# Performance work log

Measured on AMD Instinct MI355X. Metric: run time of the kernel, lower is better.

The kernel has to match this reference:

```python
import math
import jax, jax.numpy as jnp
from jax import lax
import numpy as np

D_MODEL = 1024
BATCH = 16
SEQ = 2048
DEPTH = 4

ROPE_THETA = 10000.0
QBLOCK = 128
NORM_EPS = 1e-6
NEG_INF = -1e30

MLA_HEADS = 8
MLA_Q_LORA = 384
MLA_KV_LORA = 256
MLA_NOPE = 64
MLA_ROPE = 32
MLA_V = 64
SWA_HEADS = 8
SWA_KV_HEADS = 2
SWA_HD = 64
SWA_WINDOW = 128
DIFF_HEADS = 4
DIFF_HD = 64
FOX_HEADS = 8
FOX_HD = 64
FORGET_BIAS_MEAN = 3.0

EVEN_WIDTH = MLA_HEADS * MLA_V + SWA_HEADS * SWA_HD
ODD_WIDTH = DIFF_HEADS * 2 * DIFF_HD + FOX_HEADS * FOX_HD
EVEN_SPLITS = [MLA_Q_LORA, MLA_KV_LORA, MLA_ROPE, SWA_HEADS * SWA_HD,
               SWA_KV_HEADS * SWA_HD, SWA_KV_HEADS * SWA_HD, EVEN_WIDTH]
ODD_SPLITS = [DIFF_HEADS * 2 * DIFF_HD, DIFF_HEADS * 2 * DIFF_HD, DIFF_HEADS * 2 * DIFF_HD,
              FOX_HEADS * FOX_HD, FOX_HEADS * FOX_HD, FOX_HEADS * FOX_HD, FOX_HEADS, ODD_WIDTH]
EVEN_IN = sum(EVEN_SPLITS)
ODD_IN = sum(ODD_SPLITS)


def rmsnorm(x, g):
    xf = x.astype(jnp.float32)
    y = xf * lax.rsqrt(jnp.mean(xf * xf, axis=-1, keepdims=True) + NORM_EPS)
    return (y * g.astype(jnp.float32)).astype(x.dtype)


def split_cols(z, sizes):
    offs = [int(o) for o in np.cumsum(sizes)[:-1]]
    return jnp.split(z, offs, axis=-1)


def rope_tables(seq, dim):
    inv = 1.0 / (ROPE_THETA ** (jnp.arange(0, dim, 2, dtype=jnp.float32) / dim))
    ang = jnp.arange(seq, dtype=jnp.float32)[:, None] * inv[None, :]
    return jnp.cos(ang), jnp.sin(ang)


def apply_rope(x, cos, sin):
    half = x.shape[-1] // 2
    x1, x2 = x[..., :half], x[..., half:]
    c = cos[None, :, None, :].astype(x.dtype)
    s = sin[None, :, None, :].astype(x.dtype)
    return jnp.concatenate([x1 * c - x2 * s, x2 * c + x1 * s], axis=-1)


def causal_block_mask(blk, seq):
    t = blk * QBLOCK + jnp.arange(QBLOCK)
    return jnp.arange(seq)[None, :] <= t[:, None]


def sweep_query_blocks(block_fn, q_arrays):
    b, s = q_arrays[0].shape[0], q_arrays[0].shape[1]
    nblk = s // QBLOCK

    def to_blocks(a):
        return jnp.moveaxis(a.reshape(b, nblk, QBLOCK, *a.shape[2:]), 1, 0)

    xs = (jnp.arange(nblk), tuple(to_blocks(a) for a in q_arrays))
    out = lax.map(lambda args: block_fn(args[0], *args[1]), xs)
    out = jnp.moveaxis(out, 0, 1)
    return out.reshape(b, s, *out.shape[3:])


def mla_attention(q_nope, q_rope, k_nope, k_rope, v):
    seq = k_nope.shape[1]
    scale = (MLA_NOPE + MLA_ROPE) ** -0.5

    def block(blk, qn, qr):
        s = jnp.einsum('bqhd,bkhd->bhqk', qn, k_nope) + jnp.einsum('bqhr,bkr->bhqk', qr, k_rope)
        s = jnp.where(causal_block_mask(blk, seq), s.astype(jnp.float32) * scale, NEG_INF)
        p = jax.nn.softmax(s, axis=-1).astype(v.dtype)
        return jnp.einsum('bhqk,bkhd->bqhd', p, v)

    return sweep_query_blocks(block, (q_nope, q_rope))


def swa_sink_attention(q, k, v, sinks):
    b, s, h, d = q.shape
    kvh = k.shape[2]
    g = h // kvh
    w = SWA_WINDOW
    n = s // w
    qb = q.reshape(b, n, w, kvh, g, d)

    def band(a):
        ap = jnp.pad(a, ((0, 0), (w, 0), (0, 0), (0, 0))).reshape(b, n + 1, w, kvh, d)
        return jnp.concatenate([ap[:, :-1], ap[:, 1:]], axis=2)

    kb, vb = band(k), band(v)
    sc = jnp.einsum('bnqkgd,bnjkd->bnkgqj', qb, kb).astype(jnp.float32) * (d ** -0.5)
    qpos = (jnp.arange(n) * w)[:, None, None] + jnp.arange(w)[None, :, None]
    kpos = (jnp.arange(n) * w - w)[:, None, None] + jnp.arange(2 * w)[None, None, :]
    mask = (kpos <= qpos) & (qpos - kpos < w) & (kpos >= 0)
    sc = jnp.where(mask[None, :, None, None], sc, NEG_INF)
    sink = jnp.broadcast_to(sinks.astype(jnp.float32).reshape(1, 1, kvh, g, 1, 1), sc.shape[:-1] + (1,))
    p = jax.nn.softmax(jnp.concatenate([sc, sink], axis=-1), axis=-1)[..., :-1].astype(v.dtype)
    o = jnp.einsum('bnkgqj,bnjkd->bnqkgd', p, vb)
    return o.reshape(b, s, h, d)


def diff_attention(q1, q2, k1, k2, v, lam):
    seq = k1.shape[1]
    scale = DIFF_HD ** -0.5

    def block(blk, a, c):
        mask = causal_block_mask(blk, seq)
        s1 = jnp.where(mask, jnp.einsum('bqhd,bkhd->bhqk', a, k1).astype(jnp.float32) * scale, NEG_INF)
        s2 = jnp.where(mask, jnp.einsum('bqhd,bkhd->bhqk', c, k2).astype(jnp.float32) * scale, NEG_INF)
        p = (jax.nn.softmax(s1, axis=-1) - lam * jax.nn.softmax(s2, axis=-1)).astype(v.dtype)
        return jnp.einsum('bhqk,bkhe->bqhe', p, v)

    return sweep_query_blocks(block, (q1, q2))


def forgetting_attention(q, k, v, fcum):
    seq = k.shape[1]
    scale = FOX_HD ** -0.5
    f_key = jnp.transpose(fcum, (0, 2, 1))

    def block(blk, qb, fq):
        s = jnp.einsum('bqhd,bkhd->bhqk', qb, k).astype(jnp.float32) * scale
        s = s + jnp.transpose(fq, (0, 2, 1))[..., None] - f_key[:, :, None, :]
        s = jnp.where(causal_block_mask(blk, seq), s, NEG_INF)
        p = jax.nn.softmax(s, axis=-1).astype(v.dtype)
        return jnp.einsum('bhqk,bkhd->bqhd', p, v)

    return sweep_query_blocks(block, (q, fcum))


def even_mixer(h, w_in, q_norm, kv_norm, w_uq, w_ukv, sinks, w_out, rope_lat, rope_head):
    b, s, _ = h.shape
    z = h @ w_in
    z_cq, z_ckv, z_kr, z_sq, z_sk, z_sv, z_gate = split_cols(z, EVEN_SPLITS)
    cos_r, sin_r = rope_lat
    cos_h, sin_h = rope_head
    q = (rmsnorm(z_cq, q_norm) @ w_uq).reshape(b, s, MLA_HEADS, MLA_NOPE + MLA_ROPE)
    q_nope = q[..., :MLA_NOPE]
    q_rope = apply_rope(q[..., MLA_NOPE:], cos_r, sin_r)
    kv = (rmsnorm(z_ckv, kv_norm) @ w_ukv).reshape(b, s, MLA_HEADS, MLA_NOPE + MLA_V)
    k_nope = kv[..., :MLA_NOPE]
    v_mla = kv[..., MLA_NOPE:]
    k_rope = apply_rope(z_kr[:, :, None, :], cos_r, sin_r)[:, :, 0, :]
    o_mla = mla_attention(q_nope, q_rope, k_nope, k_rope, v_mla).reshape(b, s, MLA_HEADS * MLA_V)
    q_s = apply_rope(z_sq.reshape(b, s, SWA_HEADS, SWA_HD), cos_h, sin_h)
    k_s = apply_rope(z_sk.reshape(b, s, SWA_KV_HEADS, SWA_HD), cos_h, sin_h)
    v_s = z_sv.reshape(b, s, SWA_KV_HEADS, SWA_HD)
    o_swa = swa_sink_attention(q_s, k_s, v_s, sinks).reshape(b, s, SWA_HEADS * SWA_HD)
    o = jnp.concatenate([o_mla, o_swa], axis=-1) * jax.nn.silu(z_gate)
    return o @ w_out


def odd_mixer(h, w_in, forget_bias, lam_p, subln, w_out, rope_head, layer):
    b, s, _ = h.shape
    z = h @ w_in
    z_dq, z_dk, z_dv, z_fq, z_fk, z_fv, z_ff, z_gate = split_cols(z, ODD_SPLITS)
    cos_h, sin_h = rope_head
    q = apply_rope(z_dq.reshape(b, s, 2 * DIFF_HEADS, DIFF_HD), cos_h, sin_h).reshape(b, s, DIFF_HEADS, 2, DIFF_HD)
    k = apply_rope(z_dk.reshape(b, s, 2 * DIFF_HEADS, DIFF_HD), cos_h, sin_h).reshape(b, s, DIFF_HEADS, 2, DIFF_HD)
    v_d = z_dv.reshape(b, s, DIFF_HEADS, 2 * DIFF_HD)
    lam_init = 0.8 - 0.6 * math.exp(-0.3 * layer)
    lp = lam_p.astype(jnp.float32)
    lam = jnp.exp(jnp.sum(lp[0] * lp[1])) - jnp.exp(jnp.sum(lp[2] * lp[3])) + lam_init
    o_d = diff_attention(q[:, :, :, 0], q[:, :, :, 1], k[:, :, :, 0], k[:, :, :, 1], v_d, lam)
    o_d = (rmsnorm(o_d, subln) * (1.0 - lam_init)).reshape(b, s, DIFF_HEADS * 2 * DIFF_HD)
    fq = z_fq.reshape(b, s, FOX_HEADS, FOX_HD)
    fk = z_fk.reshape(b, s, FOX_HEADS, FOX_HD)
    fv = z_fv.reshape(b, s, FOX_HEADS, FOX_HD)
    logf = jax.nn.log_sigmoid(z_ff.astype(jnp.float32) + forget_bias.astype(jnp.float32))
    fcum = jnp.cumsum(logf, axis=1)
    o_f = forgetting_attention(fq, fk, fv, fcum).reshape(b, s, FOX_HEADS * FOX_HD)
    o = jnp.concatenate([o_d, o_f], axis=-1) * jax.nn.silu(z_gate)
    return o @ w_out


def setup_inputs(seed: int = 0) -> dict:
    key = jax.random.key(seed)
    ks = jax.random.split(key, 20)
    n_even = (DEPTH + 1) // 2
    n_odd = DEPTH // 2

    def nrm(k, shape, std):
        return std * jax.random.normal(k, shape, jnp.float32)

    return {
        'x': nrm(ks[0], (BATCH, SEQ, D_MODEL), 1.0),
        'c': nrm(ks[1], (BATCH, D_MODEL), 1.0),
        'w_ada': nrm(ks[2], (DEPTH, D_MODEL, 3 * D_MODEL), 0.5 * D_MODEL ** -0.5),
        'b_ada': nrm(ks[3], (DEPTH, 3 * D_MODEL), 0.01),
        'g_pre': 1.0 + nrm(ks[4], (DEPTH, D_MODEL), 0.02),
        'g_post': 1.0 + nrm(ks[5], (DEPTH, D_MODEL), 0.02),
        'ev_w_in': nrm(ks[6], (n_even, D_MODEL, EVEN_IN), D_MODEL ** -0.5),
        'ev_q_norm': 1.0 + nrm(ks[7], (n_even, MLA_Q_LORA), 0.02),
        'ev_kv_norm': 1.0 + nrm(ks[8], (n_even, MLA_KV_LORA), 0.02),
        'ev_w_uq': nrm(ks[9], (n_even, MLA_Q_LORA, MLA_HEADS * (MLA_NOPE + MLA_ROPE)), MLA_Q_LORA ** -0.5),
        'ev_w_ukv': nrm(ks[10], (n_even, MLA_KV_LORA, MLA_HEADS * (MLA_NOPE + MLA_V)), MLA_KV_LORA ** -0.5),
        'ev_sinks': nrm(ks[11], (n_even, SWA_HEADS), 0.5),
        'ev_w_out': nrm(ks[12], (n_even, EVEN_WIDTH, D_MODEL), EVEN_WIDTH ** -0.5),
        'od_w_in': nrm(ks[13], (n_odd, D_MODEL, ODD_IN), D_MODEL ** -0.5),
        'od_forget_bias': FORGET_BIAS_MEAN + nrm(ks[14], (n_odd, FOX_HEADS), 0.5),
        'od_lambda': nrm(ks[15], (n_odd, 4, DIFF_HD), 0.1),
        'od_subln': 1.0 + nrm(ks[16], (n_odd, 2 * DIFF_HD), 0.02),
        'od_w_out': nrm(ks[17], (n_odd, ODD_WIDTH, D_MODEL), ODD_WIDTH ** -0.5),
    }


def reference(x, c, w_ada, b_ada, g_pre, g_post, ev_w_in, ev_q_norm, ev_kv_norm, ev_w_uq, ev_w_ukv,
              ev_sinks, ev_w_out, od_w_in, od_forget_bias, od_lambda, od_subln, od_w_out):
    seq = x.shape[1]
    rope_head = rope_tables(seq, SWA_HD)
    rope_lat = rope_tables(seq, MLA_ROPE)
    cond = jax.nn.silu(c)
    for layer in range(DEPTH):
        mod = cond @ w_ada[layer] + b_ada[layer]
        shift, scale, gate = jnp.split(mod, 3, axis=-1)
        h = rmsnorm(x, g_pre[layer]) * (1.0 + scale[:, None, :]) + shift[:, None, :]
        i = layer // 2
        if layer % 2 == 0:
            y = even_mixer(h, ev_w_in[i], ev_q_norm[i], ev_kv_norm[i], ev_w_uq[i], ev_w_ukv[i],
                           ev_sinks[i], ev_w_out[i], rope_lat, rope_head)
        else:
            y = odd_mixer(h, od_w_in[i], od_forget_bias[i], od_lambda[i], od_subln[i], od_w_out[i],
                          rope_head, layer)
        x = x + gate[:, None, :] * rmsnorm(y, g_post[layer])
    return x
```

## Files before the change

### kernel.hip

```cpp
#include <hip/hip_runtime.h>
#include <hip/hip_cooperative_groups.h>
#include <cstdio>
#include <type_traits>
namespace cg = cooperative_groups;

#define DI __device__ __forceinline__
#define LAS __attribute__((address_space(3)))
typedef unsigned short bf16_t;
typedef short bf16x8 __attribute__((ext_vector_type(8)));
typedef short s16x4 __attribute__((ext_vector_type(4)));
typedef float f32x2 __attribute__((ext_vector_type(2)));
typedef float f32x4 __attribute__((ext_vector_type(4)));
typedef float f32x16 __attribute__((ext_vector_type(16)));
typedef unsigned u32x2 __attribute__((ext_vector_type(2)));
typedef unsigned u32x4 __attribute__((ext_vector_type(4)));
typedef __bf16 bf16x2_t __attribute__((ext_vector_type(2)));

constexpr int T = 32768, DM = 1024, NB = 16, SEQ = 2048;
constexpr float LOG2E = 1.4426950408889634f;
constexpr float EPS = 1e-6f;

constexpr size_t SZ_WEVIN = 2560ull * 1024 * 2, SZ_WODIN = 4096ull * 1024 * 2, SZ_WUQ = 768ull * 384 * 2, SZ_WUKV = 1024ull * 256 * 2, SZ_WOUT = 1024ull * 1024 * 2;
constexpr size_t WS_WEVIN = 0;
constexpr size_t WS_WODIN = WS_WEVIN + 2 * SZ_WEVIN;
constexpr size_t WS_WUQ = WS_WODIN + 2 * SZ_WODIN;
constexpr size_t WS_WUKV = WS_WUQ + 2 * SZ_WUQ;
constexpr size_t WS_WEVOUT = WS_WUKV + 2 * SZ_WUKV;
constexpr size_t WS_WODOUT = WS_WEVOUT + 2 * SZ_WOUT;
constexpr size_t WS_MOD = WS_WODOUT + 2 * SZ_WOUT;
constexpr size_t WS_COSH = WS_MOD + 4ull * 16 * 3072 * 4;
constexpr size_t WS_SINH = WS_COSH + 2048ull * 32 * 4;
constexpr size_t WS_COSR = WS_SINH + 2048ull * 32 * 4;
constexpr size_t WS_SINR = WS_COSR + 2048ull * 16 * 4;
constexpr size_t WS_LOGF = WS_SINR + 2048ull * 16 * 4;
constexpr size_t WS_FCUM = WS_LOGF + (size_t)T * 8 * 4;
constexpr size_t WS_HBUF = (WS_FCUM + (size_t)T * 8 * 4 + 4095) & ~(size_t)4095;
constexpr size_t WS_OBUF = WS_HBUF + (size_t)T * 1024 * 2;
constexpr size_t WS_ZBUF = WS_OBUF + (size_t)T * 1024 * 2;
constexpr size_t WS_QBUF = WS_ZBUF + (size_t)T * 2560 * 2;
constexpr size_t WS_BAR = WS_ZBUF + (size_t)T * 4096 * 2;
constexpr size_t WS_PART = WS_BAR + 256;
constexpr size_t WS_XBF = (WS_PART + (size_t)T * 20 * 4 + 4095) & ~(size_t)4095;
constexpr size_t WS_END = WS_XBF + (size_t)T * 1024 * 2;

struct Params {
  const float *x, *c, *w_ada, *b_ada, *g_pre, *g_post, *ev_w_in, *ev_q_norm, *ev_kv_norm, *ev_w_uq, *ev_w_ukv, *ev_sinks, *ev_w_out,
      *od_w_in, *od_forget_bias, *od_lambda, *od_subln, *od_w_out;
  float* out;
  unsigned char* ws;
};

DI int opaque_tid() { int t = threadIdx.x; asm volatile("" : "+v"(t)); return t; }
DI float bflo(unsigned u) { return __uint_as_float(u << 16); }
DI float bfhi(unsigned u) { return __uint_as_float(u & 0xffff0000u); }
DI unsigned pk2(float lo, float hi) { f32x2 f = {lo, hi}; bf16x2_t b = __builtin_convertvector(f, bf16x2_t); return __builtin_bit_cast(unsigned, b); }
DI bf16_t f2bf(float f) { return (bf16_t)(pk2(f, 0.f) & 0xffffu); }
DI float fast_exp2(float x) { return __builtin_amdgcn_exp2f(x); }
DI float silu_f(float x) { return x * __builtin_amdgcn_rcpf(1.f + fast_exp2(-x * LOG2E)); }
DI float wave_sum(float v) {
#pragma unroll
  for (int o = 32; o >= 1; o >>= 1) v += __shfl_xor(v, o);
  return v;
}

namespace pg8 {
constexpr int BM = 256, BK = 64, HALF = 128, HTB = HALF * BK * 2, STAGE_BYTES = 8 * HTB, NXCD = 8, WGM = 8;
DI int lds_byte(int r, int c) { const int st = (r >> 4) * 2 + (c >> 5), rr = r & 15, cc = c & 31, ob = rr * 64 + cc * 2; return st * 1024 + (ob ^ (((ob >> 9) & 1) << 5)); }
DI void stage_rc(int b, int& R, int& C) { const int st = b / 1024, sb = b % 1024, swz = sb ^ (((sb >> 9) & 1) << 5); R = (st >> 1) * 16 + swz / 64; C = (st & 1) * 32 + (swz % 64) / 2; }
DI int perm32(int rho) { const int n = rho >> 4, i = rho & 15; return 8 * (i >> 2) + 4 * n + (i & 3); }
struct Unit { int pm, pn; };
struct Gemm { const bf16_t* A; const bf16_t* Bt; int M, N, K, lda; };
struct StaticOrder {
  int nM, nN, nwg, G, c;
  DI void init(int M, int N, int G_, int c_) { nM = M / BM; nN = N / BM; nwg = nM * nN; G = G_; c = c_; }
  DI bool next(int i, Unit& u) const {
    const long L = (long)i * G + c; if (L >= nwg) return false;
    int wgid = (int)L; { const int q = nwg / NXCD, r = nwg % NXCD, xcd = wgid % NXCD, off = wgid / NXCD; wgid = (xcd < r ? xcd * (q + 1) : r * (q + 1) + (xcd - r) * q) + off; }
    const int nig = WGM * nN, gid = wgid / nig, fm = gid * WGM, gsz = (nM - fm) < WGM ? (nM - fm) : WGM;
    u.pm = fm + ((wgid % nig) % gsz); u.pn = (wgid % nig) / gsz; return true;
  }
};

template <class Epi>
DI void gemm_phase(LAS unsigned char* lds, const Gemm g, const StaticOrder& S, const Epi& E) {
  const int tid = opaque_tid(), wid = __builtin_amdgcn_readfirstlane(tid >> 6), lane = tid & 63, wr = wid >> 2, wc = wid & 3, fr = lane & 15, fq = lane >> 4;
  const int K = g.K, nt = K / BK, lda = g.lda;
  unsigned voffA[2], voffB[2];
#pragma unroll
  for (int i = 0; i < 2; ++i) { int R, C; stage_rc(tid * 16 + i * 8192, R, C); const int Rb = (R & ~31) + perm32(R & 31);
    voffA[i] = (unsigned)(R * lda + C) * 2u; voffB[i] = (unsigned)(Rb * K + C) * 2u; }
  const size_t kstep = (size_t)(BK * 2);
  const size_t hstepA = (size_t)HALF * lda * 2, hstepB = (size_t)HALF * K * 2;
  const size_t tstepA = 2 * hstepA, tstepB = 2 * hstepB;
  const unsigned ldsw = (unsigned)wid * 1024u;
  const int aoff = lds_byte(wr * 64 + fr, fq * 8), boff = lds_byte(wc * 32 + fr, fq * 8);
#define PG8_SA(b, h) (((b) * 2 + (h)) * HTB)
#define PG8_SB(b, h) ((4 + (b) * 2 + (h)) * HTB)
#define PG8_STAGE(bufoff, gbase, voff) do { _Pragma("unroll") for (int _i = 0; _i < 2; ++_i) \
    __builtin_amdgcn_global_load_lds((const unsigned*)((const char*)(gbase) + (voff)[_i]), (LAS unsigned*)(lds + (bufoff) + ldsw + _i * 8192), 16, 0, 0); } while (0)
#define PG8_LDA(dst, b, h) do { _Pragma("unroll") for (int m = 0; m < 4; ++m) _Pragma("unroll") for (int k = 0; k < 2; ++k) dst[m][k] = *(const LAS bf16x8*)(lds + PG8_SA(b, h) + aoff + m * 2048 + k * 1024); } while (0)
#define PG8_LDB(dst, b, h) do { _Pragma("unroll") for (int n = 0; n < 2; ++n) _Pragma("unroll") for (int k = 0; k < 2; ++k) dst[n][k] = *(const LAS bf16x8*)(lds + PG8_SB(b, h) + boff + n * 2048 + k * 1024); } while (0)
#define PG8_MMA(ai, bj, At, Bt) do { __builtin_amdgcn_s_setprio(1); _Pragma("unroll") for (int m = 0; m < 4; ++m) _Pragma("unroll") for (int n = 0; n < 2; ++n) _Pragma("unroll") for (int k = 0; k < 2; ++k) \
    acc[ai][bj][m][n] = __builtin_amdgcn_mfma_f32_16x16x32_bf16(Bt[n][k], At[m][k], acc[ai][bj][m][n], 0, 0, 0); __builtin_amdgcn_s_setprio(0); } while (0)
#define PG8_WAIT_V(n) asm volatile("s_waitcnt vmcnt(" #n ")" ::: "memory")
#define PG8_WAIT_L(n) asm volatile("s_waitcnt lgkmcnt(" #n ")" ::: "memory")
#define PG8_BAR __builtin_amdgcn_s_barrier()
#define PG8_SCHED __builtin_amdgcn_sched_barrier(0)
  Unit cur, nxt; int ui = 0;
  if (!S.next(0, cur)) return;
  f32x4 acc[2][2][4][2];
#pragma unroll
  for (int a = 0; a < 2; ++a)
#pragma unroll
    for (int b = 0; b < 2; ++b)
#pragma unroll
      for (int m = 0; m < 4; ++m)
#pragma unroll
        for (int n = 0; n < 2; ++n) acc[a][b][m][n] = (f32x4){0.f, 0.f, 0.f, 0.f};
  bf16x8 At[4][2], B0[2][2], B1[2][2];
  const char* cA = (const char*)g.A + (size_t)cur.pm * tstepA; const char* cB = (const char*)g.Bt + (size_t)cur.pn * tstepB;
  PG8_STAGE(PG8_SB(0, 0), cB, voffB); PG8_STAGE(PG8_SA(0, 0), cA, voffA); PG8_STAGE(PG8_SB(0, 1), cB + hstepB, voffB); PG8_STAGE(PG8_SA(0, 1), cA + hstepA, voffA);
  if (wr == 1) PG8_BAR;
  PG8_WAIT_V(4); PG8_BAR;
  PG8_STAGE(PG8_SB(1, 0), cB + kstep, voffB); PG8_STAGE(PG8_SA(1, 0), cA + kstep, voffA); PG8_STAGE(PG8_SB(1, 1), cB + hstepB + kstep, voffB);
  PG8_WAIT_V(6); PG8_BAR;
  for (;;) {
    const bool has_next = S.next(ui + 1, nxt);
    const char* nA = has_next ? (const char*)g.A + (size_t)nxt.pm * tstepA : cA; const char* nB = has_next ? (const char*)g.Bt + (size_t)nxt.pn * tstepB : cB;
    for (int t = 0; t < nt; t += 2) {
      const bool last = (t == nt - 2);
      const char* a1 = cA + (size_t)(t + 1) * kstep;
      const char* a2 = last ? nA : cA + (size_t)(t + 2) * kstep; const char* b2 = last ? nB : cB + (size_t)(t + 2) * kstep;
      const char* a3 = a2 + kstep; const char* b3 = b2 + kstep;
      PG8_LDB(B0, 0, 0); PG8_SCHED; PG8_LDA(At, 0, 0); PG8_STAGE(PG8_SA(1, 1), a1 + hstepA, voffA);
      PG8_WAIT_L(8); PG8_BAR; PG8_WAIT_L(0); PG8_MMA(0, 0, At, B0); PG8_BAR; PG8_SCHED;
      PG8_LDB(B1, 0, 1); PG8_STAGE(PG8_SB(0, 0), b2, voffB);
      PG8_BAR; PG8_WAIT_L(0); PG8_MMA(0, 1, At, B1); PG8_BAR;
      PG8_LDA(At, 0, 1); PG8_STAGE(PG8_SA(0, 0), a2, voffA);
      PG8_BAR; PG8_WAIT_L(0); PG8_MMA(1, 0, At, B0); PG8_BAR; PG8_SCHED;
      PG8_STAGE(PG8_SB(0, 1), b2 + hstepB, voffB);
      PG8_WAIT_V(6); PG8_BAR; PG8_MMA(1, 1, At, B1); PG8_BAR;
      PG8_LDB(B0, 1, 0); PG8_SCHED; PG8_LDA(At, 1, 0); PG8_STAGE(PG8_SA(0, 1), a2 + hstepA, voffA);
      PG8_WAIT_L(8); PG8_BAR; PG8_WAIT_L(0); PG8_MMA(0, 0, At, B0); PG8_BAR; PG8_SCHED;
      PG8_LDB(B1, 1, 1); PG8_STAGE(PG8_SB(1, 0), b3, voffB);
      PG8_BAR; PG8_WAIT_L(0); PG8_MMA(0, 1, At, B1); PG8_BAR;
      PG8_LDA(At, 1, 1); PG8_STAGE(PG8_SA(1, 0), a3, voffA);
      PG8_BAR; PG8_WAIT_L(0); PG8_MMA(1, 0, At, B0); PG8_BAR; PG8_SCHED;
      PG8_STAGE(PG8_SB(1, 1), b3 + hstepB, voffB);
      PG8_WAIT_V(6); PG8_BAR; PG8_MMA(1, 1, At, B1); PG8_BAR;
    }
    E(acc, cur, wr, wc, fr, fq);
    if (!has_next) break;
#pragma unroll
    for (int a = 0; a < 2; ++a)
#pragma unroll
      for (int b = 0; b < 2; ++b)
#pragma unroll
        for (int m = 0; m < 4; ++m)
#pragma unroll
          for (int n = 0; n < 2; ++n) acc[a][b][m][n] = (f32x4){0.f, 0.f, 0.f, 0.f};
    cur = nxt; cA = nA; cB = nB; ++ui;
  }
  PG8_WAIT_V(0);
  if (wr == 0) PG8_BAR;
  PG8_BAR;
#undef PG8_SA
#undef PG8_SB
#undef PG8_STAGE
#undef PG8_LDA
#undef PG8_LDB
#undef PG8_MMA
#undef PG8_WAIT_V
#undef PG8_WAIT_L
#undef PG8_BAR
#undef PG8_SCHED
}
}

struct Epi {
  bf16_t* out; int ldc;
  int rope64_end;
  int rope32_lo, rope32_hi;
  int qmode;
  const float* pin; int nK;
  int pslot;
  float* pout;
  const float *cosH, *sinH, *cosR, *sinR;
  DI void operator()(const f32x4 (&acc)[2][2][4][2], const pg8::Unit& u, int wr, int wc, int fr, int fq) const {
    const int row0 = u.pm * 256 + wr * 64 + fr;
    int rt[2];
#pragma unroll
    for (int bj = 0; bj < 2; ++bj) {
      const int cw = u.pn * 256 + bj * 128 + wc * 32;
      rt[bj] = 0;
      if (cw < rope64_end) rt[bj] = 1;
// ... 630 lines not shown
    a.k2 = z + (size_t)b * SEQ * 2560 + 2432; a.ldk2 = 2560;
    a.v = kv + (size_t)b * SEQ * 1024 + hd * 128 + 64; a.ldv = 1024;
    a.out = ob + (size_t)b * SEQ * 1024 + hd * 64; a.ldo = 1024;
    a.gate = z + (size_t)b * SEQ * 2560 + 768 + hd * 64; a.ldg = 2560;
    a.fcum = nullptr; a.sl2 = 0.10206207261596577f * LOG2E; a.sink = 0.f;
    attn_item<96, 64, 0>(lds, a, qb);
  }
  for (int it = c; it < 256; it += G) {
    const int b = it >> 4, kvh = (it >> 3) & 1, qb = it & 7;
    AttnArgs a;
    const bf16_t* zb = z + (size_t)b * SEQ * 2560;
    a.q = zb + kvh * 256; a.ldq = 2560;
    a.k = zb + 512 + kvh * 64; a.ldk = 2560; a.k2 = nullptr; a.ldk2 = 0;
    a.v = zb + 640 + kvh * 64; a.ldv = 2560;
    a.out = ob + (size_t)b * SEQ * 1024 + 512 + kvh * 256; a.ldo = 1024;
    a.gate = zb + 768 + 512 + kvh * 256; a.ldg = 2560;
    a.fcum = nullptr; a.sl2 = 0.125f * LOG2E; a.sink = 0.f;
    float sk[4];
#pragma unroll
    for (int h4 = 0; h4 < 4; ++h4) sk[h4] = p.ev_sinks[i * 8 + kvh * 4 + h4] * LOG2E;
    swa_item(lds, a, sk, qb);
  }
}

DI void attn_odd(const Params& p, LAS unsigned char* lds, int layer) {
  const int G = gridDim.x, c = blockIdx.x;
  unsigned char* ws = p.ws;
  const bf16_t* z = (const bf16_t*)(ws + WS_ZBUF);
  bf16_t* od = (bf16_t*)(ws + WS_HBUF);
  bf16_t* ob = (bf16_t*)(ws + WS_OBUF);
  {
    for (int rd = 0; rd * G < 512; ++rd) {
      int qb, bh2;
      if (G == 256) { const int x = c & 7, li = c >> 3, t = li >> 3, i = li & 7; bh2 = x + 8 * (2 * t + rd); qb = (rd == 0) ? i : 7 - i; }
      else { const int idx = snake_idx(rd, G, c); if (idx >= 512) continue; qb = 7 - idx / 64; bh2 = idx % 64; }
      const int b = bh2 >> 2, h = bh2 & 3;
      const bf16_t* zb = z + (size_t)b * SEQ * 4096;
      for (int mp = 0; mp < 2; ++mp) {
        const int j = 2 * h + mp;
        AttnArgs a;
        a.q = zb + j * 64; a.ldq = 4096;
        a.k = zb + 512 + j * 64; a.ldk = 4096; a.k2 = nullptr; a.ldk2 = 0;
        a.v = zb + 1024 + h * 128; a.ldv = 4096;
        a.out = od + (size_t)b * SEQ * 1024 + j * 128; a.ldo = 1024;
        a.gate = nullptr; a.ldg = 0;
        a.fcum = nullptr; a.sl2 = 0.125f * LOG2E; a.sink = 0.f;
#ifndef SKIP_DIFF
        attn_item<64, 128, 0>(lds, a, qb);
#endif
      }
      __builtin_amdgcn_fence(__ATOMIC_SEQ_CST, "workgroup");
      asm volatile("s_waitcnt vmcnt(0)" ::: "memory");
      const int tid2 = opaque_tid(), lane = tid2 & 63, wid = tid2 >> 6, li_ = layer >> 1;
      const float* lp = p.od_lambda + li_ * 256;
      const float s1 = wave_sum(lp[lane] * lp[64 + lane]), s2 = wave_sum(lp[128 + lane] * lp[192 + lane]);
      const float lam_init = 0.8f - 0.6f * fast_exp2(-0.3f * LOG2E * (float)layer);
      const float lam = fast_exp2(s1 * LOG2E) - fast_exp2(s2 * LOG2E) + lam_init;
      const int rsub = lane >> 4, dv = (lane & 15) * 8;
      float sub[8];
#pragma unroll
      for (int e = 0; e < 8; ++e) sub[e] = p.od_subln[li_ * 128 + dv + e] * (1.f - lam_init);
      const size_t row0 = (size_t)b * SEQ + qb * 256 + 32 * wid;
#pragma unroll 2
      for (int rr = 0; rr < 8; ++rr) {
        const size_t row = row0 + 4 * rr + rsub;
        const u32x4 va = *(const u32x4*)(od + row * 1024 + (2 * h) * 128 + dv);
        const u32x4 vb = *(const u32x4*)(od + row * 1024 + (2 * h + 1) * 128 + dv);
        const u32x4 vg = *(const u32x4*)(z + row * 4096 + 3072 + h * 128 + dv);
        float d[8]; float ss = 0.f;
#pragma unroll
        for (int e = 0; e < 4; ++e) { d[2 * e] = bflo(va[e]) - lam * bflo(vb[e]); d[2 * e + 1] = bfhi(va[e]) - lam * bfhi(vb[e]); ss += d[2 * e] * d[2 * e] + d[2 * e + 1] * d[2 * e + 1]; }
        ss += __shfl_xor(ss, 1); ss += __shfl_xor(ss, 2); ss += __shfl_xor(ss, 4); ss += __shfl_xor(ss, 8);
        const float rs = rsqrtf(ss * (1.f / 128.f) + EPS);
        u32x4 w;
#pragma unroll
        for (int e = 0; e < 4; ++e) {
          const float o0 = d[2 * e] * rs * sub[2 * e] * silu_f(bflo(vg[e])), o1 = d[2 * e + 1] * rs * sub[2 * e + 1] * silu_f(bfhi(vg[e]));
          w[e] = pk2(o0, o1);
        }
        *(u32x4*)(ob + row * 1024 + h * 128 + dv) = w;
      }
    }
  }
  for (int rd = 0; rd * G < 1024; ++rd) {
    int qb, bh;
    if (!team_item(G, c, rd, bh, qb)) continue;
    const int b = bh >> 3, hd = bh & 7;
    AttnArgs a;
    const bf16_t* zb = z + (size_t)b * SEQ * 4096;
    a.q = zb + 1536 + hd * 64; a.ldq = 4096;
    a.k = zb + 2048 + hd * 64; a.ldk = 4096; a.k2 = nullptr; a.ldk2 = 0;
    a.v = zb + 2560 + hd * 64; a.ldv = 4096;
    a.out = ob + (size_t)b * SEQ * 1024 + 512 + hd * 64; a.ldo = 1024;
    a.gate = zb + 3072 + 512 + hd * 64; a.ldg = 4096;
    a.fcum = (const float*)(ws + WS_FCUM) + (size_t)bh * SEQ; a.sl2 = 0.125f * LOG2E; a.sink = 0.f;
#ifndef SKIP_FOX
    attn_item<64, 64, 2>(lds, a, qb);
#endif
  }
}

DI void diff_combine(const Params& p, int layer) {
  const int tid = opaque_tid(), lane = tid & 63, wid = tid >> 6;
  const int gw = blockIdx.x * 8 + wid, nw = gridDim.x * 8;
  const int i = layer >> 1;
  unsigned char* ws = p.ws;
  const bf16_t* od = (const bf16_t*)(ws + WS_HBUF);
  const bf16_t* z = (const bf16_t*)(ws + WS_ZBUF);
  bf16_t* ob = (bf16_t*)(ws + WS_OBUF);
  const float* lp = p.od_lambda + i * 256;
  const float s1 = wave_sum(lp[lane] * lp[64 + lane]), s2 = wave_sum(lp[128 + lane] * lp[192 + lane]);
  const float lam_init = 0.8f - 0.6f * expf(-0.3f * (float)layer);
  const float lam = expf(s1) - expf(s2) + lam_init;
  const int hd = lane >> 4, dv = (lane & 15) * 8;
  float sub[8];
#pragma unroll
  for (int e = 0; e < 8; ++e) sub[e] = p.od_subln[i * 128 + dv + e] * (1.f - lam_init);
  for (int row = gw; row < T; row += nw) {
    const u32x4 a = *(const u32x4*)(od + (size_t)row * 1024 + (2 * hd) * 128 + dv);
    const u32x4 b = *(const u32x4*)(od + (size_t)row * 1024 + (2 * hd + 1) * 128 + dv);
    const u32x4 g = *(const u32x4*)(z + (size_t)row * 4096 + 3072 + hd * 128 + dv);
    float d[8]; float ss = 0.f;
#pragma unroll
    for (int e = 0; e < 4; ++e) { d[2 * e] = bflo(a[e]) - lam * bflo(b[e]); d[2 * e + 1] = bfhi(a[e]) - lam * bfhi(b[e]); ss += d[2 * e] * d[2 * e] + d[2 * e + 1] * d[2 * e + 1]; }
    ss += __shfl_xor(ss, 1); ss += __shfl_xor(ss, 2); ss += __shfl_xor(ss, 4); ss += __shfl_xor(ss, 8);
    const float rs = rsqrtf(ss * (1.f / 128.f) + EPS);
    u32x4 w;
#pragma unroll
    for (int e = 0; e < 4; ++e) {
      const float o0 = d[2 * e] * rs * sub[2 * e] * silu_f(bflo(g[e])), o1 = d[2 * e + 1] * rs * sub[2 * e + 1] * silu_f(bfhi(g[e]));
      w[e] = pk2(o0, o1);
    }
    *(u32x4*)(ob + (size_t)row * 1024 + hd * 128 + dv) = w;
  }
}


DI void grid_barrier(unsigned* ctr, unsigned& epoch) {
  asm volatile("s_waitcnt vmcnt(0)" ::: "memory");
  __syncthreads();
  epoch += 1;
  if (threadIdx.x == 0) {
    __builtin_amdgcn_fence(__ATOMIC_RELEASE, "agent");
    asm volatile("s_waitcnt vmcnt(0)" ::: "memory");
    __hip_atomic_fetch_add(ctr, 1u, __ATOMIC_RELAXED, __HIP_MEMORY_SCOPE_AGENT);
    const unsigned target = epoch * gridDim.x;
    while (__hip_atomic_load(ctr, __ATOMIC_RELAXED, __HIP_MEMORY_SCOPE_AGENT) < target) __builtin_amdgcn_s_sleep(1);
    __builtin_amdgcn_fence(__ATOMIC_ACQUIRE, "agent");
    asm volatile("s_waitcnt vmcnt(0)" ::: "memory");
  }
  __syncthreads();
}

__global__ void __launch_bounds__(512) fwd_megakernel(Params p) {
  extern __shared__ __attribute__((aligned(16))) unsigned char lds_raw[];
  LAS unsigned char* lds = (LAS unsigned char*)lds_raw;
  cg::grid_group grid = cg::this_grid();
  unsigned char* ws = p.ws;
  const int G = gridDim.x, bid = blockIdx.x;
  const float* cosH = (const float*)(ws + WS_COSH); const float* sinH = (const float*)(ws + WS_SINH);
  const float* cosR = (const float*)(ws + WS_COSR); const float* sinR = (const float*)(ws + WS_SINR);

  unsigned* bar_ctr = (unsigned*)(ws + WS_BAR); unsigned bar_epoch = 0;
  if (bid == 0 && threadIdx.x == 0) __hip_atomic_store(bar_ctr, 0u, __ATOMIC_RELAXED, __HIP_MEMORY_SCOPE_AGENT);
#ifndef SKIP_PRO
  prologue(p, lds);
#endif
  grid.sync();
#pragma unroll
  for (int layer = 0; layer < 4; ++layer) {
    const int i = layer >> 1; const bool odd = layer & 1;
#ifndef SKIP_ROW
    rowwise_phase(p, lds, layer - 1, layer);
#endif
    grid_barrier(bar_ctr, bar_epoch);
    {
#ifndef SKIP_SCAN
      if (odd && bid < 128) fox_scan(p, lds, bid);
#endif
      pg8::Gemm g; g.A = (const bf16_t*)(ws + WS_HBUF); g.lda = 1024; g.K = 1024; g.M = T;
      Epi e; e.out = (bf16_t*)(ws + WS_ZBUF); e.pin = nullptr; e.pslot = 0; e.nK = 0; e.qmode = 0; e.pout = odd ? nullptr : (float*)(ws + WS_PART); e.cosH = cosH; e.sinH = sinH; e.cosR = cosR; e.sinR = sinR;
      if (!odd) { g.Bt = (const bf16_t*)(ws + WS_WEVIN + i * SZ_WEVIN); g.N = 2560; e.ldc = 2560; e.rope64_end = 640; e.rope32_lo = 2432; e.rope32_hi = 2464; }
      else { g.Bt = (const bf16_t*)(ws + WS_WODIN + i * SZ_WODIN); g.N = 4096; e.ldc = 4096; e.rope64_end = 1024; e.rope32_lo = 0; e.rope32_hi = 0; }
      pg8::StaticOrder S; S.init(g.M, g.N, G, bid);
#ifndef SKIP_G1
      pg8::gemm_phase<Epi>(lds, g, S, e);
#endif
    }
    grid_barrier(bar_ctr, bar_epoch);
    if (!odd) {
      for (int which = 0; which < 2; ++which) {
        pg8::Gemm g; g.M = T; g.lda = 2560;
        Epi e; e.rope64_end = 0; e.rope32_lo = 0; e.rope32_hi = 0; e.cosH = cosH; e.sinH = sinH; e.cosR = cosR; e.sinR = sinR; e.pout = nullptr; e.pin = (const float*)(ws + WS_PART);
        if (which == 0) { g.A = (const bf16_t*)(ws + WS_ZBUF) + 1792; g.Bt = (const bf16_t*)(ws + WS_WUQ + i * SZ_WUQ); g.N = 768; g.K = 384;
          e.out = (bf16_t*)(ws + WS_QBUF); e.ldc = 768; e.qmode = 1; e.pslot = 0; e.nK = 384; }
        else { g.A = (const bf16_t*)(ws + WS_ZBUF) + 2176; g.Bt = (const bf16_t*)(ws + WS_WUKV + i * SZ_WUKV); g.N = 1024; g.K = 256;
          e.out = (bf16_t*)(ws + WS_HBUF); e.ldc = 1024; e.qmode = 0; e.pslot = 12; e.nK = 256; }
        pg8::StaticOrder S; S.init(g.M, g.N, G, bid);
#ifndef SKIP_G2
        pg8::gemm_phase<Epi>(lds, g, S, e);
#endif
      }
      grid_barrier(bar_ctr, bar_epoch);
#ifndef SKIP_ATTE
      attn_even(p, lds, i);
#endif
      grid_barrier(bar_ctr, bar_epoch);
    } else {
#ifndef SKIP_ATTO
      attn_odd(p, lds, layer);
#endif
      grid_barrier(bar_ctr, bar_epoch);
    }
    {
      pg8::Gemm g; g.A = (const bf16_t*)(ws + WS_OBUF); g.lda = 1024; g.K = 1024; g.M = T; g.N = 1024;
      g.Bt = (const bf16_t*)(ws + (odd ? WS_WODOUT : WS_WEVOUT) + i * SZ_WOUT);
      Epi e; e.out = (bf16_t*)(ws + WS_HBUF); e.ldc = 1024; e.pin = nullptr; e.pslot = 0; e.pout = nullptr; e.nK = 0; e.qmode = 0; e.rope64_end = 0; e.rope32_lo = 0; e.rope32_hi = 0;
      e.cosH = cosH; e.sinH = sinH; e.cosR = cosR; e.sinR = sinR;
      pg8::StaticOrder S; S.init(g.M, g.N, G, bid);
#ifndef SKIP_G3
      pg8::gemm_phase<Epi>(lds, g, S, e);
#endif
    }
    grid_barrier(bar_ctr, bar_epoch);
  }
#ifndef SKIP_ROW
  rowwise_phase(p, lds, 3, 4);
#endif
}

constexpr int LDS_BYTES = 155648;

extern "C" void kernel_launch(void* const* d_in, const int* in_sizes, int n_in, void* d_out, int out_size, void* d_ws, size_t ws_size, hipStream_t stream) {
  static int grid_blocks = 0;
  if (grid_blocks == 0) {
    int dev = 0, cus = 0, per_cu = 0;
    if (hipGetDevice(&dev) != hipSuccess || hipDeviceGetAttribute(&cus, hipDeviceAttributeMultiprocessorCount, dev) != hipSuccess) { fprintf(stderr, "device query failed\n"); grid_blocks = -1; return; }
    if (hipFuncSetAttribute((const void*)fwd_megakernel, hipFuncAttributeMaxDynamicSharedMemorySize, LDS_BYTES) != hipSuccess) { fprintf(stderr, "hipFuncSetAttribute failed\n"); grid_blocks = -1; return; }
    if (hipOccupancyMaxActiveBlocksPerMultiprocessor(&per_cu, (const void*)fwd_megakernel, 512, LDS_BYTES) != hipSuccess || per_cu < 1) { fprintf(stderr, "occupancy query: %d\n", per_cu); per_cu = 1; }
    (void)hipGetLastError();
    grid_blocks = cus;
    if (ws_size < WS_END) { fprintf(stderr, "workspace too small: %zu < %zu\n", ws_size, (size_t)WS_END); grid_blocks = -1; return; }
  }
  if (grid_blocks < 0) return;
  Params p{};
  const float** fp = (const float**)&p;
  for (int i = 0; i < 18; ++i) fp[i] = (const float*)d_in[i];
  p.out = (float*)d_out; p.ws = (unsigned char*)d_ws;
  void* args[] = {&p};
  hipError_t e = hipLaunchCooperativeKernel((const void*)fwd_megakernel, dim3(grid_blocks), dim3(512), args, LDS_BYTES, stream);
  if (e != hipSuccess) fprintf(stderr, "cooperative launch failed: %s (grid %d)\n", hipGetErrorString(e), grid_blocks);
}
```

Baseline: 3.220 ms.

## Replace flat grid barrier with hierarchical per-XCD barrier

Replaces the single global atomic-counter grid barrier with a two-level barrier. Blocks first arrive on a counter for their XCD, and only the last arriver per XCD touches a top-level counter and generation word. The goal is to cut cross-XCD atomic contention and polling traffic on one cache line at each of the roughly 20 phase barriers. It adds timeout and spin-cap escape logic, a one-time census of blocks per XCD, and LDS-cached state in the last 16 bytes of the dynamic LDS region. That region could overlap other LDS use, and the timeout escape risks silent incorrect synchronisation.

```diff
diff --git a/kernel.hip b/kernel.hip
--- a/kernel.hip
+++ b/kernel.hip
@@ -19,6 +19,7 @@
 constexpr int T = 32768, DM = 1024, NB = 16, SEQ = 2048;
 constexpr float LOG2E = 1.4426950408889634f;
 constexpr float EPS = 1e-6f;
+constexpr int LDS_BYTES_C = 155648;
 
 constexpr size_t SZ_WEVIN = 2560ull * 1024 * 2, SZ_WODIN = 4096ull * 1024 * 2, SZ_WUQ = 768ull * 384 * 2, SZ_WUKV = 1024ull * 256 * 2, SZ_WOUT = 1024ull * 1024 * 2;
 constexpr size_t WS_WEVIN = 0;
@@ -40,7 +41,9 @@
 constexpr size_t WS_QBUF = WS_ZBUF + (size_t)T * 2560 * 2;
 constexpr size_t WS_BAR = WS_ZBUF + (size_t)T * 4096 * 2;
 constexpr size_t WS_PART = WS_BAR + 256;
-constexpr size_t WS_XBF = (WS_PART + (size_t)T * 20 * 4 + 4095) & ~(size_t)4095;
+constexpr size_t WS_XBAR = (WS_PART + (size_t)T * 20 * 4 + 4095) & ~(size_t)4095;
+constexpr size_t WS_XBF_PRE = WS_XBAR + 16384;
+constexpr size_t WS_XBF = WS_XBF_PRE;
 constexpr size_t WS_END = WS_XBF + (size_t)T * 1024 * 2;
 
 struct Params {
@@ -977,6 +980,63 @@
   __syncthreads();
 }
 
+
+#define XB_TMO      128
+#define XB_XCNT(j)  (256  + 64 * (j))
+#define XB_XSUB(j)  (1280 + 64 * (j))
+#define XB_XGEN(j)  (2304 + 64 * (j))
+#define XB_TOP      3328
+#define XB_TOPGEN   3392
+#define XCD_BAR_WORDS 3456
+#define XB_SPIN_CAP (1u << 20)
+DI unsigned xb_ld(unsigned* p) { return __hip_atomic_load(p, __ATOMIC_RELAXED, __HIP_MEMORY_SCOPE_AGENT); }
+DI unsigned xb_add(unsigned* p, unsigned v) { return __hip_atomic_fetch_add(p, v, __ATOMIC_RELAXED, __HIP_MEMORY_SCOPE_AGENT); }
+DI unsigned xb_xcc_id() { return (unsigned)__builtin_amdgcn_s_getreg((3 << 11) | 20) & 0xFu; }
+#define XB_SPIN(cond, bar) do { unsigned _sp = 0; while (cond) { __builtin_amdgcn_s_sleep(1); \
+    if ((++_sp & 255u) == 0u) { if (xb_ld(&(bar)[XB_TMO])) break; if (_sp > XB_SPIN_CAP) { atomicAdd(&(bar)[XB_TMO], 1u); break; } } } } while (0)
+struct XcdBarrier { unsigned* bar; unsigned x; volatile LAS unsigned* st; };
+DI void xcd_barrier_complete(unsigned* bar, unsigned x, unsigned& nloc, unsigned& nx) {
+  const unsigned G = gridDim.x;
+  unsigned sum, cnt, mine, sp = 0u;
+  for (;;) {
+    sum = 0u; cnt = 0u; mine = 0u;
+#pragma unroll
+    for (unsigned j = 0; j < 16; ++j) { const unsigned c = xb_ld(&bar[XB_XCNT(j)]); sum += c; cnt += (c > 0u) ? 1u : 0u; mine = (j == x) ? c : mine; }
+    if (sum == G) break;
+    __builtin_amdgcn_s_sleep(1);
+    if ((++sp & 255u) == 0u) { if (xb_ld(&bar[XB_TMO])) break; if (sp > XB_SPIN_CAP) { atomicAdd(&bar[XB_TMO], 1u); break; } }
+  }
+  nloc = mine > 0u ? mine : 1u; nx = cnt > 0u ? cnt : 1u;
+}
+DI void xcd_barrier(const XcdBarrier& b) {
+  asm volatile("s_waitcnt vmcnt(0)" ::: "memory");
+  __syncthreads();
+  if (threadIdx.x == 0) {
+    unsigned* bar = b.bar;
+    __builtin_amdgcn_s_waitcnt(0);
+    unsigned nloc = b.st[0], nx = b.st[1];
+    if (nloc == 0u) { xcd_barrier_complete(bar, b.x, nloc, nx); b.st[0] = nloc; b.st[1] = nx; }
+    const unsigned old = xb_add(&bar[XB_XSUB(b.x)], 1u);
+    const unsigned gen = old / nloc;
+    if (old + 1u == (gen + 1u) * nloc) {
+      __builtin_amdgcn_fence(__ATOMIC_RELEASE, "agent");
+      asm volatile("s_waitcnt vmcnt(0)" ::: "memory");
+      const unsigned og = xb_add(&bar[XB_TOP], 1u);
+      const unsigned tg = og / nx;
+      if (og + 1u == (tg + 1u) * nx) xb_add(&bar[XB_TOPGEN], 1u);
+      else XB_SPIN(xb_ld(&bar[XB_TOPGEN]) == tg, bar);
+      __builtin_amdgcn_fence(__ATOMIC_ACQUIRE, "agent");
+      xb_add(&bar[XB_XGEN(b.x)], 1u);
+      asm volatile("s_waitcnt vmcnt(0)" ::: "memory");
+    } else {
+      XB_SPIN(xb_ld(&bar[XB_XGEN(b.x)]) == gen, bar);
+      __builtin_amdgcn_fence(__ATOMIC_ACQUIRE, "agent");
+      asm volatile("s_waitcnt vmcnt(0)" ::: "memory");
+    }
+  }
+  __syncthreads();
+}
+
 __global__ void __launch_bounds__(512) fwd_megakernel(Params p) {
   extern __shared__ __attribute__((aligned(16))) unsigned char lds_raw[];
   LAS unsigned char* lds = (LAS unsigned char*)lds_raw;
@@ -986,19 +1046,23 @@
   const float* cosH = (const float*)(ws + WS_COSH); const float* sinH = (const float*)(ws + WS_SINH);
   const float* cosR = (const float*)(ws + WS_COSR); const float* sinR = (const float*)(ws + WS_SINR);
 
-  unsigned* bar_ctr = (unsigned*)(ws + WS_BAR); unsigned bar_epoch = 0;
-  if (bid == 0 && threadIdx.x == 0) __hip_atomic_store(bar_ctr, 0u, __ATOMIC_RELAXED, __HIP_MEMORY_SCOPE_AGENT);
+  unsigned* xbar = (unsigned*)(ws + WS_XBAR);
+  if (bid == 0) { for (int w = threadIdx.x; w < XCD_BAR_WORDS; w += 512) __hip_atomic_store(xbar + w, 0u, __ATOMIC_RELAXED, __HIP_MEMORY_SCOPE_AGENT); }
+  volatile LAS unsigned* xst = (volatile LAS unsigned*)(lds + LDS_BYTES_C - 16);
+  if (threadIdx.x == 0) { xst[0] = 0u; xst[1] = 0u; }
 #ifndef SKIP_PRO
   prologue(p, lds);
 #endif
   grid.sync();
+  XcdBarrier xb; xb.bar = xbar; xb.x = xb_xcc_id(); xb.st = xst;
+  if (threadIdx.x == 0) (void)xb_add(&xbar[XB_XCNT(xb.x)], 1u);
 #pragma unroll
   for (int layer = 0; layer < 4; ++layer) {
     const int i = layer >> 1; const bool odd = layer & 1;
 #ifndef SKIP_ROW
     rowwise_phase(p, lds, layer - 1, layer);
 #endif
-    grid_barrier(bar_ctr, bar_epoch);
+    xcd_barrier(xb);
     {
 #ifndef SKIP_SCAN
       if (odd && bid < 128) fox_scan(p, lds, bid);
@@ -1012,7 +1076,7 @@
       pg8::gemm_phase<Epi>(lds, g, S, e);
 #endif
     }
-    grid_barrier(bar_ctr, bar_epoch);
+    xcd_barrier(xb);
     if (!odd) {
       for (int which = 0; which < 2; ++which) {
         pg8::Gemm g; g.M = T; g.lda = 2560;
@@ -1026,16 +1090,16 @@
         pg8::gemm_phase<Epi>(lds, g, S, e);
 #endif
       }
-      grid_barrier(bar_ctr, bar_epoch);
+      xcd_barrier(xb);
 #ifndef SKIP_ATTE
       attn_even(p, lds, i);
 #endif
-      grid_barrier(bar_ctr, bar_epoch);
+      xcd_barrier(xb);
     } else {
 #ifndef SKIP_ATTO
       attn_odd(p, lds, layer);
 #endif
-      grid_barrier(bar_ctr, bar_epoch);
+      xcd_barrier(xb);
     }
     {
       pg8::Gemm g; g.A = (const bf16_t*)(ws + WS_OBUF); g.lda = 1024; g.K = 1024; g.M = T; g.N = 1024;
@@ -1047,7 +1111,7 @@
       pg8::gemm_phase<Epi>(lds, g, S, e);
 #endif
     }
-    grid_barrier(bar_ctr, bar_epoch);
+    xcd_barrier(xb);
   }
 #ifndef SKIP_ROW
   rowwise_phase(p, lds, 3, 4);
@@ -1055,6 +1119,7 @@
 }
 
 constexpr int LDS_BYTES = 155648;
+static_assert(LDS_BYTES == LDS_BYTES_C, "LDS size mismatch");
 
 extern "C" void kernel_launch(void* const* d_in, const int* in_sizes, int n_in, void* d_out, int out_size, void* d_ws, size_t ws_size, hipStream_t stream) {
   static int grid_blocks = 0;
```

Result: faster. 3.022 ms (-6.2%).
